# Kernel optimization log

Measured on AMD Instinct MI355X. Metric: run time of the kernel, lower is better.

## Reference

```python
import math
import jax
import jax.numpy as jnp
from jax import lax
import numpy as np

D_MODEL = 1024
BATCH = 4
SEQ = 4096
DEPTH = 4

CTX_LEN = 256
GRID_W = 64
N_MIXERS = 3
N_S5 = (DEPTH + 2) // 3
N_GDN = (DEPTH + 1) // 3
N_NA = DEPTH // 3
EPS = 1e-6
F32 = jnp.float32

S5_WIDTH = D_MODEL
S5_GROUP = 16
S5_GROUPS = S5_WIDTH // S5_GROUP
S5_STATE = 64
S5_DT_MIN = 1e-3
S5_DT_MAX = 1e-1

GDN_HEAD_DIM = 128
GDN_HEADS = D_MODEL // GDN_HEAD_DIM
GDN_WIDTH = GDN_HEADS * GDN_HEAD_DIM
GDN_CONV = 5
GDN_CHUNK = 64

NA_HEAD_DIM = 64
NA_HEADS = D_MODEL // NA_HEAD_DIM
NA_WIDTH = NA_HEADS * NA_HEAD_DIM
NA_KH_MAX = 8
NA_KW = 16


def rmsnorm(x, g):
    xf = x.astype(F32)
    y = xf * lax.rsqrt(jnp.mean(xf * xf, axis=-1, keepdims=True) + EPS)
    return (y * g.astype(F32)).astype(x.dtype)


def l2norm(t):
    return t * lax.rsqrt(jnp.sum(t * t, axis=-1, keepdims=True) + EPS)


def split_heads(t, n_heads):
    b, n, _ = t.shape
    return t.reshape(b, n, n_heads, -1).transpose(0, 2, 1, 3)


def merge_heads(t):
    b, h, n, d = t.shape
    return t.transpose(0, 2, 1, 3).reshape(b, n, h * d)


def adaln(cond, w, b):
    m = jax.nn.silu(cond) @ w + b
    return jnp.split(m, 3, axis=-1)


def s5_discretize(lam_re, lam_im, log_dt, b_re, b_im):
    lr = lam_re.astype(F32)
    li = lam_im.astype(F32)
    dt = jnp.exp(log_dt.astype(F32))[:, None]
    mag = jnp.exp(lr * dt)
    a_re = mag * jnp.cos(li * dt)
    a_im = mag * jnp.sin(li * dt)
    den = lr * lr + li * li
    f_re = ((a_re - 1.0) * lr + a_im * li) / den
    f_im = (a_im * lr - (a_re - 1.0) * li) / den
    br = b_re.astype(F32)
    bi = b_im.astype(F32)
    bb_re = f_re[..., None] * br - f_im[..., None] * bi
    bb_im = f_re[..., None] * bi + f_im[..., None] * br
    return a_re, a_im, bb_re, bb_im


def _complex_affine_combine(e1, e2):
    a1r, a1i, b1r, b1i = e1
    a2r, a2i, b2r, b2i = e2
    ar = a1r * a2r - a1i * a2i
    ai = a1r * a2i + a1i * a2r
    br = a2r * b1r - a2i * b1i + b2r
    bi = a2r * b1i + a2i * b1r + b2i
    return ar, ai, br, bi


def s5_scan(a_re, a_im, bu_re, bu_im, s0_re=None, s0_im=None, reverse=False):
    n = bu_re.shape[0]
    ar = jnp.broadcast_to(a_re[None, None], (n, 1) + a_re.shape)
    ai = jnp.broadcast_to(a_im[None, None], (n, 1) + a_im.shape)
    cum_re, cum_im, s_re, s_im = lax.associative_scan(
        _complex_affine_combine, (ar, ai, bu_re, bu_im), reverse=reverse, axis=0)
    if s0_re is not None:
        s_re, s_im = (s_re + cum_re * s0_re - cum_im * s0_im,
                      s_im + cum_re * s0_im + cum_im * s0_re)
    return s_re, s_im


def s5_group_time_major(u):
    b, n, _ = u.shape
    return u.astype(F32).transpose(1, 0, 2).reshape(n, b, S5_GROUPS, S5_GROUP)


def s5_drive(ug, bb_re, bb_im):
    return (jnp.einsum('tbgc,gpc->tbgp', ug, bb_re),
            jnp.einsum('tbgc,gpc->tbgp', ug, bb_im))


def s5_readout(s_re, s_im, cr, ci):
    return jnp.einsum('tbgp,gcp->tbgc', s_re, cr) - jnp.einsum('tbgp,gcp->tbgc', s_im, ci)


def s5_output(yg, z, glu_w, glu_b, out_w):
    n, b = yg.shape[:2]
    y = yg.reshape(n, b, S5_WIDTH).transpose(1, 0, 2)
    gl = jax.nn.gelu(y)
    ga, gb = jnp.split(gl @ glu_w.astype(F32) + glu_b.astype(F32), 2, axis=-1)
    y = ga * jax.nn.sigmoid(gb) * jax.nn.silu(z.astype(F32))
    return y.astype(z.dtype) @ out_w


def s5_mixer(a_lat, a_ctx, in_w, lam_re, lam_im, log_dt, b_re, b_im, c_re, c_im,
             d_skip, glu_w, glu_b, out_w, need_ctx_out):
    u_l, z_l = jnp.split(a_lat @ in_w, 2, axis=-1)
    u_c, z_c = jnp.split(a_ctx @ in_w, 2, axis=-1)
    ug_l = s5_group_time_major(u_l)
    ug_c = s5_group_time_major(u_c)
    d_g = d_skip.astype(F32).reshape(S5_GROUPS, S5_GROUP)
    y_l = ug_l * d_g
    y_c = ug_c * d_g
    for dr in range(2):
        rev = dr == 1
        a_re, a_im, bb_re, bb_im = s5_discretize(lam_re[dr], lam_im[dr], log_dt[dr], b_re[dr], b_im[dr])
        cr = c_re[dr].astype(F32)
        ci = c_im[dr].astype(F32)
        bc_re, bc_im = s5_drive(ug_c, bb_re, bb_im)
        sc_re, sc_im = s5_scan(a_re, a_im, bc_re, bc_im, reverse=rev)
        last = 0 if rev else -1
        bl_re, bl_im = s5_drive(ug_l, bb_re, bb_im)
        sl_re, sl_im = s5_scan(a_re, a_im, bl_re, bl_im, sc_re[last], sc_im[last], reverse=rev)
        y_l = y_l + s5_readout(sl_re, sl_im, cr, ci)
        if need_ctx_out:
            y_c = y_c + s5_readout(sc_re, sc_im, cr, ci)
    out_l = s5_output(y_l, z_l, glu_w, glu_b, out_w)
    out_c = s5_output(y_c, z_c, glu_w, glu_b, out_w) if need_ctx_out else None
    return out_l, out_c


def short_conv_silu(t, w):
    ch = t.shape[-1]
    k = w.shape[0]
    y = lax.conv_general_dilated(t, w[:, None, :].astype(t.dtype), window_strides=(1,),
                                 padding=[(k // 2, k // 2)],
                                 dimension_numbers=('NWC', 'WIO', 'NWC'),
                                 feature_group_count=ch)
    return jax.nn.silu(y)


def gated_delta_chunked(q, k, v, g, beta, s0):
    bsz, nh, n, dk = q.shape
    dv = v.shape[-1]
    cs = GDN_CHUNK
    nc = n // cs

    def chunks(t):
        return t.reshape((bsz, nh, nc, cs) + t.shape[3:])

    q = chunks(q * dk ** -0.5)
    k = chunks(k)
    v = chunks(v)
    g = jnp.cumsum(chunks(g), axis=-1)
    beta = chunks(beta)
    causal = jnp.tril(jnp.ones((cs, cs), dtype=bool))
    strict = jnp.tril(jnp.ones((cs, cs), dtype=bool), -1)
    decay = jnp.exp(jnp.where(causal, g[..., :, None] - g[..., None, :], -jnp.inf))
    kb = k * beta[..., None]
    lower = jnp.where(strict, jnp.einsum('bhncd,bhnsd->bhncs', kb, k) * decay, 0.0)
    eye = jnp.eye(cs, dtype=F32)
    rhs = jnp.concatenate([v * beta[..., None], kb * jnp.exp(g)[..., None]], axis=-1)
    uw = lax.linalg.triangular_solve(lower + eye, rhs, left_side=True, lower=True,
                                     unit_diagonal=True)
    u = uw[..., :dv]
    w = uw[..., dv:]
    a_qk = jnp.einsum('bhncd,bhnsd->bhncs', q, k) * decay

    def step(state, blk):
        q_i, k_i, u_i, w_i, g_i, a_i = blk
        v_new = u_i - jnp.einsum('bhcd,bhde->bhce', w_i, state)
        o_i = (jnp.einsum('bhcd,bhde->bhce', q_i * jnp.exp(g_i)[..., None], state)
               + jnp.einsum('bhcs,bhse->bhce', a_i, v_new))
        g_last = g_i[..., -1]
        k_dec = k_i * jnp.exp(g_last[..., None] - g_i)[..., None]
        state = state * jnp.exp(g_last)[..., None, None] + jnp.einsum('bhcd,bhce->bhde', k_dec, v_new)
        return state, o_i

    blocks = tuple(jnp.moveaxis(t, 2, 0) for t in (q, k, u, w, g, a_qk))
    state, o = lax.scan(step, s0, blocks)
    o = jnp.moveaxis(o, 0, 2).reshape(bsz, nh, n, dv)
    return state, o


def gdn_project(h, in_w, conv_w, a_log, dt_bias):
    b, n, _ = h.shape
    wd, nh = GDN_WIDTH, GDN_HEADS
    p = h @ in_w
    qkv = short_conv_silu(p[..., :3 * wd], conv_w)
    q, k, v = [split_heads(t, nh).astype(F32) for t in jnp.split(qkv, 3, axis=-1)]
    z = p[..., 3 * wd:4 * wd]
    ab = p[..., 4 * wd:].astype(F32)
    a_raw = ab[..., :2 * nh].reshape(b, n, 2, nh).transpose(2, 0, 3, 1)
    b_raw = ab[..., 2 * nh:].reshape(b, n, 2, nh).transpose(2, 0, 3, 1)
    g = -jnp.exp(a_log.astype(F32))[:, None, :, None] * jax.nn.softplus(
        a_raw + dt_bias.astype(F32)[:, None, :, None])
    beta = jax.nn.sigmoid(b_raw)
    return l2norm(q), l2norm(k), v, z, g, beta


def tflip(t, rev):
    return jnp.flip(t, axis=2) if rev else t


def gdn_output(o, z, norm_g, out_w):
    y = rmsnorm(o.transpose(0, 2, 1, 3), norm_g)
    b, n = z.shape[:2]
    y = y.reshape(b, n, GDN_WIDTH) * jax.nn.silu(z.astype(F32))
    return y.astype(z.dtype) @ out_w


def gdn_mixer(a_lat, a_ctx, in_w, conv_w, a_log, dt_bias, norm_g, out_w, need_ctx_out):
    ql, kl, vl, zl, gl, bl = gdn_project(a_lat, in_w, conv_w, a_log, dt_bias)
    qc, kc, vc, zc, gc, bc = gdn_project(a_ctx, in_w, conv_w, a_log, dt_bias)
    bsz = a_lat.shape[0]
    s0 = jnp.zeros((bsz, GDN_HEADS, GDN_HEAD_DIM, GDN_HEAD_DIM), F32)
    o_l = jnp.zeros_like(vl)
    o_c = jnp.zeros_like(vc)
    for dr in range(2):
        rev = dr == 1
        s_c, oc = gated_delta_chunked(tflip(qc, rev), tflip(kc, rev), tflip(vc, rev),
                                      tflip(gc[dr], rev), tflip(bc[dr], rev), s0)
        _, ol = gated_delta_chunked(tflip(ql, rev), tflip(kl, rev), tflip(vl, rev),
                                    tflip(gl[dr], rev), tflip(bl[dr], rev), s_c)
        o_l = o_l + tflip(ol, rev)
        if need_ctx_out:
            o_c = o_c + tflip(oc, rev)
    out_l = gdn_output(o_l, zl, norm_g, out_w)
    out_c = gdn_output(o_c, zc, norm_g, out_w) if need_ctx_out else None
    return out_l, out_c


def na_mixer(a_lat, a_ctx, in_w, rpb, out_w, need_ctx_out):
    bsz, n, _ = a_lat.shape
    rows = n // GRID_W
    kh = min(NA_KH_MAX, rows)
    scale = NA_HEAD_DIM ** -0.5
    q, k, v, z = jnp.split(a_lat @ in_w, 4, axis=-1)
    qc, kc, vc, zc = jnp.split(a_ctx @ in_w, 4, axis=-1)
    q, k, v = [split_heads(t, NA_HEADS) for t in (q, k, v)]
    qc, kc, vc = [split_heads(t, NA_HEADS) for t in (qc, kc, vc)]
    grid_shape = (bsz, NA_HEADS, rows, GRID_W, NA_HEAD_DIM)
    q_g, k_g, v_g = q.reshape(grid_shape), k.reshape(grid_shape), v.reshape(grid_shape)
    cols = np.arange(GRID_W)
    col_start = np.clip(cols - NA_KW // 2, 0, GRID_W - NA_KW)
    col_idx = col_start[:, None] + np.arange(NA_KW)[None, :]
    col_off = col_idx - cols[:, None] + (NA_KW - 1)
# ... rest of the reference not shown
```

## Files before the change

### kernel.hip

```cpp
#include <hip/hip_runtime.h>
#include <hip/hip_cooperative_groups.h>
#include <cstdio>
namespace cg = cooperative_groups;

typedef unsigned short bf16_t;
typedef __attribute__((ext_vector_type(8))) short bf16x8;
typedef __attribute__((ext_vector_type(4))) short bf16x4;
typedef __attribute__((ext_vector_type(16))) float f32x16;
typedef __attribute__((ext_vector_type(4))) float f32x4;
#define DI __device__ __forceinline__
typedef __attribute__((address_space(3))) unsigned lds_u32;

constexpr int D = 1024;
constexpr int NB = 4;
constexpr int SEQ = 4096;
constexpr int CTX = 256;
constexpr int TPB = SEQ + CTX;
constexpr int NT = NB * TPB;
constexpr int NTHREADS = 256;
constexpr int GDN_R = 8;
constexpr int GDN_NCH = 68;
constexpr int GDN_ROUNDS = (GDN_NCH + GDN_R - 1) / GDN_R;

constexpr size_t MiB = 1024 * 1024;
constexpr size_t UNIT = (size_t)NT * 1024 * 2;
constexpr size_t WS_MOD = 0;
constexpr size_t WS_BAR = 245760;
constexpr size_t WS_HCTX = 262144;
constexpr size_t WS_AB = WS_HCTX + 4 * MiB;
constexpr size_t WS_SST = WS_AB + (size_t)NT * 32 * 4;
constexpr size_t WS_WT = WS_SST + 4 * MiB;
constexpr size_t WT_S5_IN = 0;
constexpr size_t WT_S5_GLU = WT_S5_IN + 4 * MiB;
constexpr size_t WT_S5_OUT = WT_S5_GLU + 4 * MiB;
constexpr size_t WT_S5_APOW = WT_S5_OUT + 2 * MiB;
constexpr size_t WT_S5_BBAR = WT_S5_APOW + 2 * 64 * 17 * 64 * 8;
constexpr size_t WT_S5_KTAB = WT_S5_BBAR + 2 * 64 * 64 * 16 * 8;
constexpr size_t WT_S5_OPT = WT_S5_KTAB + 2 * 64 * 16 * 256 * 4;
constexpr size_t WT_S5_BPT = WT_S5_OPT + (size_t)64 * 256 * 512 * 2;
constexpr size_t WT_S5_END = WT_S5_BPT + (size_t)64 * 256 * 256 * 2;
constexpr size_t WT_G_IN = 0;
constexpr size_t WT_G_OUT = WT_G_IN + (size_t)4352 * 1024 * 2;
constexpr size_t WT_G_HALO = WT_G_OUT + 2 * MiB;
constexpr size_t WT_G_W = WT_G_HALO + (size_t)272 * 4 * 3072 * 2;
constexpr size_t WT_G_AQK = WT_G_W + (size_t)2 * 64 * GDN_R * 64 * 128 * 2;
constexpr size_t WT_G_GC = WT_G_AQK + (size_t)64 * GDN_R * 64 * 64 * 2;
constexpr size_t WT_G_END = WT_G_GC + (size_t)2 * 64 * GDN_R * 64 * 4;
static_assert((size_t)64 * GDN_R * 64 * 64 * 2 <= (size_t)272 * 4 * 3072 * 2, "Aqk set 1 must fit the halo region");
constexpr size_t WT_N_IN = 0;
constexpr size_t WT_N_OUT = 8 * MiB;
constexpr size_t WT_SIZE = (WT_S5_END > WT_G_END ? WT_S5_END : WT_G_END);
constexpr size_t WS_BIG = (WS_WT + WT_SIZE + 255) / 256 * 256;
constexpr size_t WS_END = WS_BIG + 6 * UNIT;
static_assert(WS_END <= 256 * MiB, "workspace too large");

struct Params {
  const float *x, *c, *ctx, *c_ctx, *ada_w, *ada_b, *pre_g, *post_g;
  const float *s5_in_w, *s5_lam_re, *s5_lam_im, *s5_log_dt, *s5_b_re, *s5_b_im, *s5_c_re, *s5_c_im, *s5_d, *s5_glu_w, *s5_glu_b, *s5_out_w;
  const float *gdn_in_w, *gdn_conv_w, *gdn_a_log, *gdn_dt_bias, *gdn_norm_g, *gdn_out_w;
  const float *na_in_w, *na_rpb, *na_out_w;
  float* out;
  unsigned char* ws;
  int ph_lo, ph_hi;
};

DI bf16_t f2bf(float x) { return __builtin_bit_cast(unsigned short, (__bf16)x); }
DI float bf2f(bf16_t b) { return __uint_as_float(((unsigned)b) << 16); }
DI float wsum(float v) {
#pragma unroll
  for (int o = 32; o > 0; o >>= 1) v += __shfl_xor(v, o);
  return v;
}
DI float sigmoidf_(float x) { return __builtin_amdgcn_rcpf(1.f + __expf(-x)); }
DI float siluf_(float x) { return x * __builtin_amdgcn_rcpf(1.f + __expf(-x)); }
DI float geluf_(float x) { float u = 1.5957691216057308f * (x + 0.044715f * x * x * x); return x * __builtin_amdgcn_rcpf(1.f + __expf(-u)); }
DI int crow(int i, int h) { return (i & 3) + 8 * (i >> 2) + 4 * h; }
DI void lds_barrier() { asm volatile("s_waitcnt lgkmcnt(0)" ::: "memory"); __builtin_amdgcn_s_barrier(); asm volatile("" ::: "memory"); }
DI int opaque(int v) { asm volatile("" : "+v"(v)); return v; }
DI int imin(int a, int b) { return a < b ? a : b; }
DI int imax(int a, int b) { return a > b ? a : b; }


#define XB_TMO      128
#define XB_XCNT(j)  (256  + 64 * (j))
#define XB_XSUB(j)  (1280 + 64 * (j))
#define XB_XGEN(j)  (2304 + 64 * (j))
#define XB_TOP      3328
#define XB_TOPGEN   3392
#define XCD_BAR_WORDS 3456
#define XB_SPIN_CAP (1u << 18)
#define LAS __attribute__((address_space(3)))
DI unsigned xb_ld(unsigned* p)              { return __hip_atomic_load(p, __ATOMIC_RELAXED, __HIP_MEMORY_SCOPE_AGENT); }
DI unsigned xb_add(unsigned* p, unsigned v) { return __hip_atomic_fetch_add(p, v, __ATOMIC_RELAXED, __HIP_MEMORY_SCOPE_AGENT); }
DI unsigned xb_xcc_id() { return (unsigned)__builtin_amdgcn_s_getreg((3 << 11) | 20) & 0xFu; }
#define XB_SPIN(cond, bar) do { unsigned _sp = 0; while (cond) { __builtin_amdgcn_s_sleep(1); \
// ... 347 lines not shown
#pragma unroll
    for (int mi = 0; mi < 2; ++mi)
#pragma unroll
      for (int ni = 0; ni < 2; ++ni)
#pragma unroll
        for (int i = 0; i < 16; ++i) acc[mi][ni][i] = 0.f;
#define STAGE1(KT, BUF, p) { \
        const int q = p * 256 + tid; \
        const int row = q >> 3, pc = q & 7; \
        const int c = pc ^ ((row >> 1) & 7); \
        const int grow = imin(tm * 128 + row, g.M - 1); \
        const int k = (KT) * 64 + c * 8; \
        const bf16_t* pa; \
        if (k < g.K1) pa = g.A + (long)bt * g.a_bs + (long)grow * g.a_rs + (long)(k >> 4) * g.a_kbs + (k & 15); \
        else { const int k2 = k - g.K1; pa = g.A2 + (long)bt * g.a2_bs + (long)grow * g.a2_rs + (long)(k2 >> 4) * g.a2_kbs + (k2 & 15); } \
        const bf16_t* pb = g.Bt + (long)bt * g.b_bs + (long)(tn * 128 + row) * g.K + k; \
        __builtin_amdgcn_global_load_lds((const unsigned*)pa, (lds_u32*)(sA + (BUF) * 8192 + q * 8), 16, 0, 0); \
        __builtin_amdgcn_global_load_lds((const unsigned*)pb, (lds_u32*)(sB + (BUF) * 8192 + q * 8), 16, 0, 0); }
#define STAGE(KT, BUF) { STAGE1(KT, BUF, 0) STAGE1(KT, BUF, 1) STAGE1(KT, BUF, 2) STAGE1(KT, BUF, 3) }
#define COMPUTE(BUF) { \
      const int ra0_ = wm * 64 + (lane & 31), ra1_ = ra0_ + 32, rb0_ = wn * 64 + (lane & 31), rb1_ = rb0_ + 32; \
      _Pragma("unroll") for (int ks = 0; ks < 4; ++ks) { \
        const int c = ks * 2 + (lane >> 5); \
        bf16x8 af0 = *(const bf16x8*)(sA + (BUF) * 8192 + ra0_ * 64 + ((c ^ ((ra0_ >> 1) & 7)) << 3)); \
        bf16x8 af1 = *(const bf16x8*)(sA + (BUF) * 8192 + ra1_ * 64 + ((c ^ ((ra1_ >> 1) & 7)) << 3)); \
        bf16x8 bf0 = *(const bf16x8*)(sB + (BUF) * 8192 + rb0_ * 64 + ((c ^ ((rb0_ >> 1) & 7)) << 3)); \
        bf16x8 bf1 = *(const bf16x8*)(sB + (BUF) * 8192 + rb1_ * 64 + ((c ^ ((rb1_ >> 1) & 7)) << 3)); \
        acc[0][0] = __builtin_amdgcn_mfma_f32_32x32x16_bf16(af0, bf0, acc[0][0], 0, 0, 0); \
        acc[0][1] = __builtin_amdgcn_mfma_f32_32x32x16_bf16(af0, bf1, acc[0][1], 0, 0, 0); \
        acc[1][0] = __builtin_amdgcn_mfma_f32_32x32x16_bf16(af1, bf0, acc[1][0], 0, 0, 0); \
        acc[1][1] = __builtin_amdgcn_mfma_f32_32x32x16_bf16(af1, bf1, acc[1][1], 0, 0, 0); \
      } }
    lds_barrier();
    STAGE(0, 0);
    asm volatile("s_waitcnt vmcnt(0)" ::: "memory");
    lds_barrier();
    for (int kt = 0; kt < nk; kt += 2) {
      STAGE(kt + 1, 1);
      COMPUTE(0);
      asm volatile("s_waitcnt vmcnt(0)" ::: "memory");
      lds_barrier();
      if (kt + 2 < nk) STAGE(kt + 2, 0);
      COMPUTE(1);
      asm volatile("s_waitcnt vmcnt(0)" ::: "memory");
      lds_barrier();
    }
#undef STAGE
#undef STAGE1
#undef COMPUTE
    gemm_epilogue(g, bt, tm * 128 + wm * 64, tn * 128 + wn * 64, acc);
  }
}

DI void gemm_phase_wide(const Gemm& g, unsigned char* smem) {
  bf16_t* sA = (bf16_t*)smem;
  bf16_t* sB = sA + 2 * 128 * 32;
  const int ntm = g.M / 128, ntn = g.N / 256, nk = g.K / 32;
  const int tiles = ntm * ntn;
  const int xcd = blockIdx.x & 7, loc = blockIdx.x >> 3, nloc = gridDim.x >> 3;
  const int t_lo = (int)((long)tiles * xcd / 8), t_hi = (int)((long)tiles * (xcd + 1) / 8);
  for (int tile = t_lo + loc; tile < t_hi; tile += nloc) {
    const int tid = opaque((int)threadIdx.x), lane = tid & 63, w = tid >> 6, wm = w >> 1, wn = w & 1;
    int tm = tile / ntn, tn = tile % ntn;
    if (ntm == 136) {
      const int li = tile - t_lo;
      const int band = li / (8 * ntn), idx = li - band * 8 * ntn;
      int row, col;
      if (band < 2) {
        const int nb = ntn >> 3, fullt = nb << 6;
        if (idx < fullt) { row = (idx & 63) >> 3; col = (idx >> 6) * 8 + (idx & 7); }
        else { const int wr = ntn - 8 * nb, i2 = idx - fullt; row = i2 / wr; col = 8 * nb + i2 % wr; }
      } else { row = 0; col = idx; }
      if (band == 1) col = ntn - 1 - col;
      tm = xcd * 17 + band * 8 + row; tn = col;
    }
    f32x16 accL[2][2], accR[2][2];
#pragma unroll
    for (int mi = 0; mi < 2; ++mi)
#pragma unroll
      for (int ni = 0; ni < 2; ++ni)
#pragma unroll
        for (int i = 0; i < 16; ++i) { accL[mi][ni][i] = 0.f; accR[mi][ni][i] = 0.f; }
#define WSTAGE_A(KT, BUF, p) { \
        const int q = p * 256 + tid; const int row = q >> 2, pc = q & 3; \
        const int c = pc ^ ((row >> 2) & 3); \
        const bf16_t* pa = g.A + (long)(tm * 128 + row) * g.a_rs + (KT) * 32 + c * 8; \
        __builtin_amdgcn_global_load_lds((const unsigned*)pa, (lds_u32*)(sA + (BUF) * 4096 + q * 8), 16, 0, 0); }
#define WSTAGE_B(KT, BUF, p) { \
        const int q = p * 256 + tid; const int row = q >> 2, pc = q & 3; \
        const int c = pc ^ ((row >> 2) & 3); \
        const bf16_t* pb = g.Bt + (long)(tn * 256 + row) * g.K + (KT) * 32 + c * 8; \
        __builtin_amdgcn_global_load_lds((const unsigned*)pb, (lds_u32*)(sB + (BUF) * 8192 + q * 8), 16, 0, 0); }
#define WSTAGE(KT, BUF) { WSTAGE_A(KT, BUF, 0) WSTAGE_A(KT, BUF, 1) WSTAGE_B(KT, BUF, 0) WSTAGE_B(KT, BUF, 1) WSTAGE_B(KT, BUF, 2) WSTAGE_B(KT, BUF, 3) }
#define WFRAG(S, BUFOFF, ROW, C) (*(const bf16x8*)((S) + (BUFOFF) + (ROW) * 32 + (((C) ^ (((ROW) >> 2) & 3)) << 3)))
#define WCOMPUTE(BUF) { \
      const int ra_ = wm * 64 + (lane & 31), rb_ = wn * 128 + (lane & 31); \
      _Pragma("unroll") for (int ks = 0; ks < 2; ++ks) { \
        const int c = ks * 2 + (lane >> 5); \
        bf16x8 a0 = WFRAG(sA, (BUF) * 4096, ra_, c), a1 = WFRAG(sA, (BUF) * 4096, ra_ + 32, c); \
        bf16x8 b0 = WFRAG(sB, (BUF) * 8192, rb_, c), b1 = WFRAG(sB, (BUF) * 8192, rb_ + 32, c); \
        bf16x8 b2 = WFRAG(sB, (BUF) * 8192, rb_ + 64, c), b3 = WFRAG(sB, (BUF) * 8192, rb_ + 96, c); \
        accL[0][0] = __builtin_amdgcn_mfma_f32_32x32x16_bf16(a0, b0, accL[0][0], 0, 0, 0); \
        accL[0][1] = __builtin_amdgcn_mfma_f32_32x32x16_bf16(a0, b1, accL[0][1], 0, 0, 0); \
        accR[0][0] = __builtin_amdgcn_mfma_f32_32x32x16_bf16(a0, b2, accR[0][0], 0, 0, 0); \
        accR[0][1] = __builtin_amdgcn_mfma_f32_32x32x16_bf16(a0, b3, accR[0][1], 0, 0, 0); \
        accL[1][0] = __builtin_amdgcn_mfma_f32_32x32x16_bf16(a1, b0, accL[1][0], 0, 0, 0); \
        accL[1][1] = __builtin_amdgcn_mfma_f32_32x32x16_bf16(a1, b1, accL[1][1], 0, 0, 0); \
        accR[1][0] = __builtin_amdgcn_mfma_f32_32x32x16_bf16(a1, b2, accR[1][0], 0, 0, 0); \
        accR[1][1] = __builtin_amdgcn_mfma_f32_32x32x16_bf16(a1, b3, accR[1][1], 0, 0, 0); \
      } }
    lds_barrier();
    WSTAGE(0, 0);
    asm volatile("s_waitcnt vmcnt(0)" ::: "memory");
    lds_barrier();
    for (int kt = 0; kt < nk; kt += 2) {
      WSTAGE(kt + 1, 1);
      WCOMPUTE(0);
      asm volatile("s_waitcnt vmcnt(0)" ::: "memory");
      lds_barrier();
      if (kt + 2 < nk) WSTAGE(kt + 2, 0);
      WCOMPUTE(1);
      asm volatile("s_waitcnt vmcnt(0)" ::: "memory");
      lds_barrier();
    }
#undef WSTAGE
#undef WSTAGE_A
#undef WSTAGE_B
#undef WFRAG
#undef WCOMPUTE
    gemm_epilogue(g, 0, tm * 128 + wm * 64, tn * 256 + wn * 128, accL);
    gemm_epilogue(g, 0, tm * 128 + wm * 64, tn * 256 + wn * 128 + 64, accR);
  }
}

DI Gemm gemm_plain(const bf16_t* A, const bf16_t* Bt, int M, int N, int K, int epi, void* C, long ldc) {
  Gemm g{};
  g.A = A; g.a_rs = K; g.a_kbs = 16; g.a_bs = 0; g.A2 = A; g.K1 = K; g.a2_rs = K; g.a2_kbs = 16; g.a2_bs = 0;
  g.Bt = Bt; g.b_bs = 0; g.M = M; g.N = N; g.K = K; g.batch = 1; g.epi = epi; g.C = C; g.ldc = ldc; g.c_bs = 0;
  return g;
}

DI void sincos_red(double ang, float& s, float& c) {
  const double twopi = 6.283185307179586476925286766559;
  double t = ang / twopi; t = t - rint(t);
  float x = (float)(t * twopi);
  s = sinf(x); c = cosf(x);
}
DI void s5_pre_a(const Params& P, int j) {
  float2* apow = (float2*)(P.ws + WS_WT + WT_S5_APOW);
  float2* bbar = (float2*)(P.ws + WS_WT + WT_S5_BBAR);
  for (int id = blockIdx.x * 256 + opaque((int)threadIdx.x); id < 2 * 64 * 64; id += gridDim.x * 256) {
    const int d = id >> 12, g = (id >> 6) & 63, p = id & 63;
    const int base = ((j * 2 + d) * 64 + g);
    const double lr = P.s5_lam_re[base * 64 + p], li = P.s5_lam_im[base * 64 + p];
    const double dt = (double)expf(P.s5_log_dt[base]);
    float are = 1.f, aim = 0.f;
    for (int k = 0; k <= 16; ++k) {
      float mag = expf((float)(k * lr * dt)); float s, c; sincos_red(k * li * dt, s, c);
      apow[((d * 64 + g) * 17 + k) * 64 + p] = make_float2(mag * c, mag * s);
      if (k == 1) { are = mag * c; aim = mag * s; }
    }
    const float lrf = (float)lr, lif = (float)li;
    const float den = lrf * lrf + lif * lif;
    const float fre = ((are - 1.f) * lrf + aim * lif) / den, fim = (aim * lrf - (are - 1.f) * lif) / den;
    for (int c = 0; c < 16; ++c) {
      float br = P.s5_b_re[(size_t)(base * 64 + p) * 16 + c], bi = P.s5_b_im[(size_t)(base * 64 + p) * 16 + c];
      bbar[((d * 64 + g) * 64 + p) * 16 + c] = make_float2(fre * br - fim * bi, fre * bi + fim * br);
    }
  }
}
DI void s5_pre_b(const Params& P, int j) {
  const float2* apow = (const float2*)(P.ws + WS_WT + WT_S5_APOW);
  const float2* bbar = (const float2*)(P.ws + WS_WT + WT_S5_BBAR);
  float* ktab = (float*)(P.ws + WS_WT + WT_S5_KTAB);
  bf16_t* opt = (bf16_t*)(P.ws + WS_WT + WT_S5_OPT);
  bf16_t* bpt = (bf16_t*)(P.ws + WS_WT + WT_S5_BPT);
  const int gt = blockIdx.x * 256 + opaque((int)threadIdx.x), gn = gridDim.x * 256;
  for (int id = gt; id < 2 * 64 * 16 * 256; id += gn) {
    const int c2 = id & 15, c = (id >> 4) & 15, k = (id >> 8) & 15, g = (id >> 12) & 63, d = id >> 18;
    const int base = ((j * 2 + d) * 64 + g);
    const float* cr = P.s5_c_re + (size_t)(base * 16 + c) * 64;
    const float* ci = P.s5_c_im + (size_t)(base * 16 + c) * 64;
    float s = 0.f;
    for (int p = 0; p < 64; ++p) {
      float2 a = apow[((d * 64 + g) * 17 + k) * 64 + p];
      float2 b = bbar[((d * 64 + g) * 64 + p) * 16 + c2];
      float xr = cr[p] * a.x - ci[p] * a.y, xi = cr[p] * a.y + ci[p] * a.x;
// ... 143 lines not shown
#pragma unroll
    for (int kk = 0; kk < 2; ++kk) qf[kk] = *(const bf16x8*)(Pb + (size_t)qtok * 4096 + hd * 64 + kk * 32 + lg * 8);
    float m = -1e30f, lsum = 0.f;
    f32x4 O[4];
#pragma unroll
    for (int dt = 0; dt < 4; ++dt) O[dt] = f32x4{0.f, 0.f, 0.f, 0.f};
    const int wq = w0 + lq;
    const int start = imin(imax(wq - 8, 0), 48);
    uint4 rk0, rk1, rk2, rk3, rv0, rv1, rv2, rv3;
    const bf16_t* vrow = Vt + (size_t)((b * 16 + hd) * 64) * TPB;
#define NA_LOAD1(p, RK, RV, STEP) { \
      const int e = tid + p * 256; \
      const int key = e >> 3, part = e & 7; \
      const int ktok = (STEP) < 4 ? (b * TPB + CTX + (r0 + (STEP) * 2 + (key >> 6)) * 64 + (key & 63)) : (b * TPB + ((STEP) - 4) * 128 + key); \
      RK = *(const uint4*)(Pb + (size_t)ktok * 4096 + 1024 + hd * 64 + part * 8); \
      const int d = e >> 4, seg = e & 15; \
      const int vpos = (STEP) < 4 ? (CTX + (r0 + (STEP) * 2 + (seg >> 3)) * 64 + (seg & 7) * 8) : (((STEP) - 4) * 128 + seg * 8); \
      RV = *(const uint4*)(vrow + (size_t)d * TPB + vpos); }
#define NA_LOAD(STEP) { NA_LOAD1(0, rk0, rv0, STEP) NA_LOAD1(1, rk1, rv1, STEP) NA_LOAD1(2, rk2, rv2, STEP) NA_LOAD1(3, rk3, rv3, STEP) }
#define NA_STORE1(p, RK, RV) { \
      const int e = tid + p * 256; \
      *(uint4*)(sK + (e >> 3) * 72 + (e & 7) * 8) = RK; \
      *(uint4*)(sV + (e >> 4) * 136 + (e & 15) * 8) = RV; }
#define NA_STORE() { NA_STORE1(0, rk0, rv0) NA_STORE1(1, rk1, rv1) NA_STORE1(2, rk2, rv2) NA_STORE1(3, rk3, rv3) }
    NA_LOAD(s_lo);
    for (int step = s_lo; step < 6; ++step) {
      __syncthreads();
      NA_STORE();
      __syncthreads();
      if (step + 1 < 6) NA_LOAD(step + 1);
      if (step < 4) na_step<true>(sK, sV, qf, m, lsum, O, rpb, hd, r, r0, step, cs, wq, start, lq, lg);
      else na_step<false>(sK, sV, qf, m, lsum, O, rpb, hd, r, r0, step, cs, wq, start, lq, lg);
    }
#undef NA_LOAD
#undef NA_LOAD1
#undef NA_STORE
#undef NA_STORE1
    lsum += __shfl_xor(lsum, 16); lsum += __shfl_xor(lsum, 32);
    const float inv = 1.f / lsum;
#pragma unroll
    for (int dt = 0; dt < 4; ++dt) {
      const int dcol = hd * 64 + dt * 16 + lg * 4;
      bf16x4 z4 = *(const bf16x4*)(Pb + (size_t)qtok * 4096 + 3072 + dcol);
      bf16x4 o4;
#pragma unroll
      for (int e = 0; e < 4; ++e) o4[e] = (short)f2bf(O[dt][e] * inv * siluf_(bf2f((bf16_t)z4[e])));
      *(bf16x4*)(Y + (size_t)qtok * D + dcol) = o4;
    }
  }
}

DI int gdn_pos(int s, int dir) { return dir == 0 ? s : (s < CTX ? CTX - 1 - s : (TPB + CTX - 1) - s); }

DI void gdn_conv(const Params& P, bf16_t* __restrict__ Pb, const bf16_t* __restrict__ Hb) {
  for (int item = blockIdx.x; item < 272 * 24; item += gridDim.x) {
    const int tid = opaque((int)threadIdx.x), cp = tid & 63, tq = tid >> 6;
    const int tile = item / 24, slab = item % 24;
    const int ch = slab * 128 + cp * 2;
    const int tok0 = tile * 64;
    const int seg_first = ((tok0 % TPB) == 0) || ((tok0 % TPB) == CTX);
    const int seg_last = (((tok0 + 64) % TPB) == 0) || (((tok0 + 64) % TPB) == CTX);
    float v0[20], v1[20];
#pragma unroll
    for (int i = 0; i < 20; ++i) {
      const int lr = tq * 16 + i - 2;
      unsigned u = 0;
      if (lr >= 0 && lr < 64) u = *(const unsigned*)(Pb + (size_t)(tok0 + lr) * 4096 + ch);
      else if (lr < 0) { if (!seg_first) u = *(const unsigned*)(Hb + ((size_t)(tile - 1) * 4 + 2 + (lr + 2)) * 3072 + ch); }
      else { if (!seg_last) u = *(const unsigned*)(Hb + ((size_t)(tile + 1) * 4 + (lr - 64)) * 3072 + ch); }
      v0[i] = __uint_as_float(u << 16); v1[i] = __uint_as_float(u & 0xffff0000u);
    }
    float w0[5], w1[5];
#pragma unroll
    for (int j = 0; j < 5; ++j) { w0[j] = P.gdn_conv_w[j * 3072 + ch]; w1[j] = P.gdn_conv_w[j * 3072 + ch + 1]; }
    __syncthreads();
#pragma unroll
    for (int i = 0; i < 16; ++i) {
      float y0 = 0.f, y1 = 0.f;
#pragma unroll
      for (int j = 0; j < 5; ++j) { y0 += w0[j] * v0[i + j]; y1 += w1[j] * v1[i + j]; }
      y0 = siluf_(y0); y1 = siluf_(y1);
      if (slab < 16) {
        float ss = wsum(y0 * y0 + y1 * y1);
        float rn = rsqrtf(ss + 1e-6f);
        y0 *= rn; y1 *= rn;
      }
      unsigned o = (unsigned)f2bf(y0) | ((unsigned)f2bf(y1) << 16);
      *(unsigned*)(Pb + (size_t)(tok0 + tq * 16 + i) * 4096 + ch) = o;
    }
    __syncthreads();
  }
}

DI void gdn_prep(const Params& P, const bf16_t* __restrict__ Pb, const float* __restrict__ AB, bf16_t* __restrict__ Ob, int c_lo, int c_hi, int set, unsigned* ctr, unsigned char* smem) {
  bf16_t* sK = (bf16_t*)smem;
  bf16_t* sQ = sK + 64 * 136;
  bf16_t* sV = sQ + 64 * 136;
  float* sL = (float*)(sV + 64 * 136);
  float* sG = sL + 64 * 68;
  float* sBt = sG + 64;
  bf16_t* Wb = (bf16_t*)(P.ws + WS_WT + WT_G_W) + (size_t)set * 512 * 8192;
  bf16_t* Aq = (bf16_t*)(P.ws + WS_WT + (set ? WT_G_HALO : WT_G_AQK));
  float* Gc = (float*)(P.ws + WS_WT + WT_G_GC) + set * 512 * 64;
  int* s_item = (int*)(sBt + 64);
  const int nc = c_hi - c_lo;
  for (;;) {
    __syncthreads();
    if (threadIdx.x == 0) *s_item = (int)atomicAdd(ctr, 1u);
    __syncthreads();
    const int item = *s_item;
    if (item >= 64 * nc) break;
    const int tid = opaque((int)threadIdx.x), lane = tid & 63, w = tid >> 6;
    const int chain = item % 64, lc = item / 64;
    const int cidx = c_lo + lc;
    const int b = chain >> 4, hd = (chain >> 1) & 7, dir = chain & 1;
    const int slot = chain * GDN_R + lc;
    bf16_t* Ub = Ob + (((size_t)(dir * 32 + b * 8 + hd)) * TPB + cidx * 64) * 128;
    __syncthreads();
#pragma unroll
    for (int p = 0; p < 4; ++p) {
      const int e = tid + p * 256; const int row = e >> 4, kc = (e & 15) * 8;
      const int tok = b * TPB + gdn_pos(cidx * 64 + row, dir);
      const bf16_t* src = Pb + (size_t)tok * 4096 + hd * 128 + kc;
      *(uint4*)(sQ + row * 136 + kc) = *(const uint4*)(src);
      *(uint4*)(sK + row * 136 + kc) = *(const uint4*)(src + 1024);
      *(uint4*)(sV + row * 136 + kc) = *(const uint4*)(src + 2048);
    }
    if (tid < 64) {
      const int tok = b * TPB + gdn_pos(cidx * 64 + tid, dir);
      const float araw = AB[(size_t)tok * 32 + dir * 8 + hd] + P.gdn_dt_bias[dir * 8 + hd];
      const float sp = araw > 20.f ? araw : log1pf(__expf(araw));
      float gl = -__expf(P.gdn_a_log[dir * 8 + hd]) * sp;
      const float beta = sigmoidf_(AB[(size_t)tok * 32 + 16 + dir * 8 + hd]);
#pragma unroll
      for (int o = 1; o < 64; o <<= 1) { float t = __shfl_up(gl, o); if (lane >= o) gl += t; }
      sG[tid] = gl; sBt[tid] = beta; sBt[68 + tid] = beta * __expf(gl);
      Gc[slot * 64 + tid] = gl;
    }
    __syncthreads();
    {
      const int mi = w >> 1, ni = w & 1, r = lane & 31, h = lane >> 5;
// ... 258 lines not shown
  unsigned char* wt = P.ws + WS_WT;
  switch (sub) {
    case 0: {
      for (int rep_ = 0; rep_ < NREP(6); ++rep_) s5_pre_c(P, j);
      Gemm g = gemm_plain(A, (const bf16_t*)(wt + WT_S5_IN), NT, 2048, 1024, EPI_BF16, Pb, 2048);
      for (int rep_ = 0; rep_ < NREP(0); ++rep_) gemm_phase(g, smem);
    } break;
    case 1: {
      Gemm g{};
      g.A = Pb; g.a_rs = 16 * 2048; g.a_kbs = 2048; g.a_bs = 16; g.A2 = Pb; g.a2_rs = g.a_rs; g.a2_kbs = g.a_kbs; g.a2_bs = 16; g.K1 = 256;
      g.Bt = (const bf16_t*)(wt + WT_S5_BPT); g.b_bs = 256 * 256; g.M = 1088; g.N = 256; g.K = 256; g.batch = 64; g.epi = EPI_F32;
      g.C = Sloc; g.ldc = 256; g.c_bs = 1088 * 256;
      for (int rep_ = 0; rep_ < NREP(0); ++rep_) gemm_phase(g, smem);
    } break;
    case 2: for (int rep_ = 0; rep_ < NREP(3); ++rep_) s5_carry(P, Sloc, Sin); break;
    case 3: {
      Gemm g{};
      g.A = Pb; g.a_rs = 16 * 2048; g.a_kbs = 2048; g.a_bs = 16; g.K1 = 256;
      g.A2 = Sin; g.a2_rs = 256; g.a2_kbs = 16; g.a2_bs = 1088 * 256;
      g.Bt = (const bf16_t*)(wt + WT_S5_OPT); g.b_bs = 256 * 512; g.M = 1088; g.N = 256; g.K = 512; g.batch = 64; g.epi = EPI_S5Y;
      g.C = Y1;
      for (int rep_ = 0; rep_ < NREP(0); ++rep_) gemm_phase(g, smem);
    } break;
    case 4: {
      Gemm g = gemm_plain(Y1, (const bf16_t*)(wt + WT_S5_GLU), NT, 2048, 1024, EPI_GLU, Y2, 1024);
      g.zsrc = Pb; g.bias = P.s5_glu_b + j * 2048;
      for (int rep_ = 0; rep_ < NREP(0); ++rep_) gemm_phase(g, smem);
    } break;
    case 5: {
      Gemm g = gemm_plain(Y2, (const bf16_t*)(wt + WT_S5_OUT), NT, 1024, 1024, EPI_F32, O, 1024);
      for (int rep_ = 0; rep_ < NREP(0); ++rep_) gemm_phase(g, smem);
    } break;
    default: break;
  }
}
DI void s5_convert(const Params& P, int j, float* lds) {
  unsigned char* wt = P.ws + WS_WT;
  convert_wt(P.s5_in_w + (size_t)j * 1024 * 2048, 1024, 2048, 2048, (bf16_t*)(wt + WT_S5_IN), 0, lds);
  convert_wt(P.s5_glu_w + (size_t)j * 1024 * 2048, 1024, 2048, 2048, (bf16_t*)(wt + WT_S5_GLU), 1, lds);
  convert_wt(P.s5_out_w + (size_t)j * 1024 * 1024, 1024, 1024, 1024, (bf16_t*)(wt + WT_S5_OUT), 0, lds);
}

DI void run_phase(const Params& P, int ph, unsigned char* smem) {
  unsigned char* big = P.ws + WS_BIG;
  unsigned char* wt = P.ws + WS_WT;
  float* lds = (float*)smem;
  if (ph == 0) { for (int rep_ = 0; rep_ < NREP(6); ++rep_) { adaln_phase(P, lds); s5_convert(P, 0, lds); s5_pre_a(P, 0); } return; }
  if (ph == 1) { for (int rep_ = 0; rep_ < NREP(6); ++rep_) { adaln_reduce(P); s5_pre_b(P, 0); } return; }
  if (ph == 2) { ew_phase(P, -1, 0, nullptr, (bf16_t*)(big + 5 * UNIT)); return; }
  if (ph >= L0_BASE && ph < E1_PH) { s5_layer_phase(P, 0, ph - L0_BASE, smem); return; }
  if (ph == E1_PH) {
    ew_phase(P, 0, 1, (const float*)(big + 3 * UNIT), (bf16_t*)(big + 5 * UNIT));
    for (int rep_ = 0; rep_ < NREP(6); ++rep_) {
    convert_wt(P.gdn_in_w, 1024, 4128, 4352, (bf16_t*)(wt + WT_G_IN), 0, lds);
    convert_wt(P.gdn_out_w, 1024, 1024, 1024, (bf16_t*)(wt + WT_G_OUT), 0, lds); }
    return;
  }
  if (ph >= L1_BASE && ph < E2_PH) {
    const int sub = ph - L1_BASE;
    bf16_t* Pb = (bf16_t*)big;
    bf16_t* A = (bf16_t*)(big + 5 * UNIT);
    bf16_t* Ob = (bf16_t*)(big + 4 * UNIT);
    float* AB = (float*)(P.ws + WS_AB);
    bf16_t* Hb = (bf16_t*)(wt + WT_G_HALO);
    if (sub == 0) {
      Gemm g = gemm_plain(A, (const bf16_t*)(wt + WT_G_IN), NT, 4352, 1024, EPI_GDNIN, Pb, 4096);
      g.C2 = AB; g.C3 = Hb;
      gemm_phase_wide(g, smem);
    } else if (sub == 1) {
      gdn_conv(P, Pb, Hb);
    } else if (sub < 3 + GDN_ROUNDS) {
      unsigned* ctr = (unsigned*)(P.ws + WS_BAR) + XCD_BAR_WORDS;
      const int rd = sub - 3;
      if (rd >= 0) { const int c_lo = rd * GDN_R, c_hi = imin(GDN_NCH, c_lo + GDN_R); gdn_chain(P, Pb, Ob, c_lo, c_hi, rd & 1, smem); }
      const int pr = rd + 1;
      if (pr < GDN_ROUNDS) { const int c_lo = pr * GDN_R, c_hi = imin(GDN_NCH, c_lo + GDN_R); gdn_prep(P, Pb, AB, Ob, c_lo, c_hi, pr & 1, ctr + pr * 16, smem); }
    } else if (sub == 3 + GDN_ROUNDS) {
      for (int rep_ = 0; rep_ < NREP(6); ++rep_) gdn_post(P, Pb, Ob, Pb, 4096);
    } else {
      Gemm g = gemm_plain(Pb, (const bf16_t*)(wt + WT_G_OUT), NT, 1024, 1024, EPI_F32, (float*)(big + 4 * UNIT), 1024);
      g.a_rs = 4096; g.a2_rs = 4096;
      for (int rep_ = 0; rep_ < NREP(0); ++rep_) gemm_phase(g, smem);
    }
    return;
  }
  if (ph == E2_PH) {
    ew_phase(P, 1, 2, (const float*)(big + 4 * UNIT), (bf16_t*)(big));
    for (int rep_ = 0; rep_ < NREP(6); ++rep_) {
    convert_wt(P.na_in_w, 1024, 4096, 4096, (bf16_t*)(wt + WT_N_IN), 0, lds);
    convert_wt(P.na_out_w, 1024, 1024, 1024, (bf16_t*)(wt + WT_N_OUT), 0, lds); }
    return;
  }
  if (ph >= L2_BASE && ph < E3_PH) {
    const int sub = ph - L2_BASE;
    bf16_t* A = (bf16_t*)big;
    bf16_t* Pb = (bf16_t*)(big + 1 * UNIT);
    bf16_t* Vt = (bf16_t*)(big + 5 * UNIT);
    bf16_t* Y1 = (bf16_t*)big;
    float* O = (float*)(big + 1 * UNIT);
    if (sub == 0) {
      Gemm g = gemm_plain(A, (const bf16_t*)(wt + WT_N_IN), NT, 4096, 1024, EPI_NAIN, Pb, 4096);
      g.C2 = Vt;
      gemm_phase_wide(g, smem);
    } else if (sub == 1) {
      for (int rep_ = 0; rep_ < NREP(1); ++rep_) na_attn(P, Pb, Vt, Y1, smem);
    } else {
      Gemm g = gemm_plain(Y1, (const bf16_t*)(wt + WT_N_OUT), NT, 1024, 1024, EPI_F32, O, 1024);
      for (int rep_ = 0; rep_ < NREP(0); ++rep_) gemm_phase(g, smem);
    }
    return;
  }
  if (ph == E3_PH) {
    ew_phase(P, 2, 3, (const float*)(big + 1 * UNIT), (bf16_t*)(big + 5 * UNIT));
    for (int rep_ = 0; rep_ < NREP(6); ++rep_) { s5_convert(P, 1, lds); s5_pre_a(P, 1); }
    return;
  }
  if (ph == PB3_PH) { for (int rep_ = 0; rep_ < NREP(6); ++rep_) s5_pre_b(P, 1); return; }
  if (ph >= L3_BASE && ph < E4_PH) { s5_layer_phase(P, 1, ph - L3_BASE, smem); return; }
  if (ph == E4_PH) { ew_phase(P, 3, -1, (const float*)(big + 3 * UNIT), nullptr); return; }
}

#ifndef NO_MEGA
__global__ void __launch_bounds__(NTHREADS, 2) mega(Params P) {
  extern __shared__ __attribute__((aligned(16))) unsigned char smem[];
  __shared__ uint4 xb_words;
  cg::grid_group grid = cg::this_grid();
  if (threadIdx.x == 0) xb_words = make_uint4(0u, 0u, 0u, 0u);
  __syncthreads();
  XcdBarrier xb = xcd_barrier_post((unsigned*)(P.ws + WS_BAR), (volatile LAS unsigned*)&xb_words);
  if (P.ph_lo < 0) grid.sync();
  for (int ph = P.ph_lo; ph < P.ph_hi; ++ph) {
    run_phase(P, ph, smem);
    if (ph + 1 < P.ph_hi) { xcd_barrier(xb); if (DUP_MASK & 32) xcd_barrier(xb); }
  }
}

#ifndef MULTI_LAUNCH
#define MULTI_LAUNCH 0
#endif

extern "C" void kernel_launch(void* const* d_in, const int* in_sizes, int n_in, void* d_out, int out_size, void* d_ws, size_t ws_size, hipStream_t stream) {
  static int grid_blocks = 0;
  if (!grid_blocks) {
    int dev = 0, cus = 0, per_cu = 0;
    hipGetDevice(&dev);
    hipDeviceGetAttribute(&cus, hipDeviceAttributeMultiprocessorCount, dev);
    hipFuncSetAttribute((const void*)mega, hipFuncAttributeMaxDynamicSharedMemorySize, GEMM_LDS_BYTES);
    hipOccupancyMaxActiveBlocksPerMultiprocessor(&per_cu, (const void*)mega, NTHREADS, GEMM_LDS_BYTES);
    if (per_cu > 2) per_cu = 2;
    if (per_cu < 1) per_cu = 1;
    grid_blocks = cus * per_cu;
    if (ws_size < WS_END) fprintf(stderr, "kernel_launch: workspace too small: %zu < %zu\n", ws_size, (size_t)WS_END);
  }
  Params p{};
  const float** f = (const float**)&p;
  for (int i = 0; i < 29; ++i) f[i] = (const float*)d_in[i];
// ... 16 lines not shown
```

Baseline: 2.874 ms.

## Drop wide GEMM path, shrink GDN input padding, vectorise GDN conv

Removes the 128x256 wide-tile GEMM and routes the GDN and NA input projections through the standard 128x128 gemm_phase. The GDN input weight padding shrinks from 4352 to 4224 columns, so fewer wasted output columns are computed. The depthwise conv now handles 8 channels per thread with 16-byte loads and stores, and its per-head L2 norm reduces with a few shuffles instead of a full wave sum. Smaller tiles give less operand reuse per tile but finer load balance. The shuffle reduction also changes the norm grouping, which has to match 128-wide heads.

```diff
diff --git a/kernel.hip b/kernel.hip
--- a/kernel.hip
+++ b/kernel.hip
@@ -40,7 +40,7 @@
 constexpr size_t WT_S5_BPT = WT_S5_OPT + (size_t)64 * 256 * 512 * 2;
 constexpr size_t WT_S5_END = WT_S5_BPT + (size_t)64 * 256 * 256 * 2;
 constexpr size_t WT_G_IN = 0;
-constexpr size_t WT_G_OUT = WT_G_IN + (size_t)4352 * 1024 * 2;
+constexpr size_t WT_G_OUT = WT_G_IN + (size_t)4224 * 1024 * 2;
 constexpr size_t WT_G_HALO = WT_G_OUT + 2 * MiB;
 constexpr size_t WT_G_W = WT_G_HALO + (size_t)272 * 4 * 3072 * 2;
 constexpr size_t WT_G_AQK = WT_G_W + (size_t)2 * 64 * GDN_R * 64 * 128 * 2;
@@ -494,87 +494,6 @@
   }
 }
 
-DI void gemm_phase_wide(const Gemm& g, unsigned char* smem) {
-  bf16_t* sA = (bf16_t*)smem;
-  bf16_t* sB = sA + 2 * 128 * 32;
-  const int ntm = g.M / 128, ntn = g.N / 256, nk = g.K / 32;
-  const int tiles = ntm * ntn;
-  const int xcd = blockIdx.x & 7, loc = blockIdx.x >> 3, nloc = gridDim.x >> 3;
-  const int t_lo = (int)((long)tiles * xcd / 8), t_hi = (int)((long)tiles * (xcd + 1) / 8);
-  for (int tile = t_lo + loc; tile < t_hi; tile += nloc) {
-    const int tid = opaque((int)threadIdx.x), lane = tid & 63, w = tid >> 6, wm = w >> 1, wn = w & 1;
-    int tm = tile / ntn, tn = tile % ntn;
-    if (ntm == 136) {
-      const int li = tile - t_lo;
-      const int band = li / (8 * ntn), idx = li - band * 8 * ntn;
-      int row, col;
-      if (band < 2) {
-        const int nb = ntn >> 3, fullt = nb << 6;
-        if (idx < fullt) { row = (idx & 63) >> 3; col = (idx >> 6) * 8 + (idx & 7); }
-        else { const int wr = ntn - 8 * nb, i2 = idx - fullt; row = i2 / wr; col = 8 * nb + i2 % wr; }
-      } else { row = 0; col = idx; }
-      if (band == 1) col = ntn - 1 - col;
-      tm = xcd * 17 + band * 8 + row; tn = col;
-    }
-    f32x16 accL[2][2], accR[2][2];
-#pragma unroll
-    for (int mi = 0; mi < 2; ++mi)
-#pragma unroll
-      for (int ni = 0; ni < 2; ++ni)
-#pragma unroll
-        for (int i = 0; i < 16; ++i) { accL[mi][ni][i] = 0.f; accR[mi][ni][i] = 0.f; }
-#define WSTAGE_A(KT, BUF, p) { \
-        const int q = p * 256 + tid; const int row = q >> 2, pc = q & 3; \
-        const int c = pc ^ ((row >> 2) & 3); \
-        const bf16_t* pa = g.A + (long)(tm * 128 + row) * g.a_rs + (KT) * 32 + c * 8; \
-        __builtin_amdgcn_global_load_lds((const unsigned*)pa, (lds_u32*)(sA + (BUF) * 4096 + q * 8), 16, 0, 0); }
-#define WSTAGE_B(KT, BUF, p) { \
-        const int q = p * 256 + tid; const int row = q >> 2, pc = q & 3; \
-        const int c = pc ^ ((row >> 2) & 3); \
-        const bf16_t* pb = g.Bt + (long)(tn * 256 + row) * g.K + (KT) * 32 + c * 8; \
-        __builtin_amdgcn_global_load_lds((const unsigned*)pb, (lds_u32*)(sB + (BUF) * 8192 + q * 8), 16, 0, 0); }
-#define WSTAGE(KT, BUF) { WSTAGE_A(KT, BUF, 0) WSTAGE_A(KT, BUF, 1) WSTAGE_B(KT, BUF, 0) WSTAGE_B(KT, BUF, 1) WSTAGE_B(KT, BUF, 2) WSTAGE_B(KT, BUF, 3) }
-#define WFRAG(S, BUFOFF, ROW, C) (*(const bf16x8*)((S) + (BUFOFF) + (ROW) * 32 + (((C) ^ (((ROW) >> 2) & 3)) << 3)))
-#define WCOMPUTE(BUF) { \
-      const int ra_ = wm * 64 + (lane & 31), rb_ = wn * 128 + (lane & 31); \
-      _Pragma("unroll") for (int ks = 0; ks < 2; ++ks) { \
-        const int c = ks * 2 + (lane >> 5); \
-        bf16x8 a0 = WFRAG(sA, (BUF) * 4096, ra_, c), a1 = WFRAG(sA, (BUF) * 4096, ra_ + 32, c); \
-        bf16x8 b0 = WFRAG(sB, (BUF) * 8192, rb_, c), b1 = WFRAG(sB, (BUF) * 8192, rb_ + 32, c); \
-        bf16x8 b2 = WFRAG(sB, (BUF) * 8192, rb_ + 64, c), b3 = WFRAG(sB, (BUF) * 8192, rb_ + 96, c); \
-        accL[0][0] = __builtin_amdgcn_mfma_f32_32x32x16_bf16(a0, b0, accL[0][0], 0, 0, 0); \
-        accL[0][1] = __builtin_amdgcn_mfma_f32_32x32x16_bf16(a0, b1, accL[0][1], 0, 0, 0); \
-        accR[0][0] = __builtin_amdgcn_mfma_f32_32x32x16_bf16(a0, b2, accR[0][0], 0, 0, 0); \
-        accR[0][1] = __builtin_amdgcn_mfma_f32_32x32x16_bf16(a0, b3, accR[0][1], 0, 0, 0); \
-        accL[1][0] = __builtin_amdgcn_mfma_f32_32x32x16_bf16(a1, b0, accL[1][0], 0, 0, 0); \
-        accL[1][1] = __builtin_amdgcn_mfma_f32_32x32x16_bf16(a1, b1, accL[1][1], 0, 0, 0); \
-        accR[1][0] = __builtin_amdgcn_mfma_f32_32x32x16_bf16(a1, b2, accR[1][0], 0, 0, 0); \
-        accR[1][1] = __builtin_amdgcn_mfma_f32_32x32x16_bf16(a1, b3, accR[1][1], 0, 0, 0); \
-      } }
-    lds_barrier();
-    WSTAGE(0, 0);
-    asm volatile("s_waitcnt vmcnt(0)" ::: "memory");
-    lds_barrier();
-    for (int kt = 0; kt < nk; kt += 2) {
-      WSTAGE(kt + 1, 1);
-      WCOMPUTE(0);
-      asm volatile("s_waitcnt vmcnt(0)" ::: "memory");
-      lds_barrier();
-      if (kt + 2 < nk) WSTAGE(kt + 2, 0);
-      WCOMPUTE(1);
-      asm volatile("s_waitcnt vmcnt(0)" ::: "memory");
-      lds_barrier();
-    }
-#undef WSTAGE
-#undef WSTAGE_A
-#undef WSTAGE_B
-#undef WFRAG
-#undef WCOMPUTE
-    gemm_epilogue(g, 0, tm * 128 + wm * 64, tn * 256 + wn * 128, accL);
-    gemm_epilogue(g, 0, tm * 128 + wm * 64, tn * 256 + wn * 128 + 64, accR);
-  }
-}
-
 DI Gemm gemm_plain(const bf16_t* A, const bf16_t* Bt, int M, int N, int K, int epi, void* C, long ldc) {
   Gemm g{};
   g.A = A; g.a_rs = K; g.a_kbs = 16; g.a_bs = 0; g.A2 = A; g.K1 = K; g.a2_rs = K; g.a2_kbs = 16; g.a2_bs = 0;
@@ -824,41 +743,58 @@
 
 DI int gdn_pos(int s, int dir) { return dir == 0 ? s : (s < CTX ? CTX - 1 - s : (TPB + CTX - 1) - s); }
 
+DI unsigned u4c(const uint4& u, int k) { return k == 0 ? u.x : (k == 1 ? u.y : (k == 2 ? u.z : u.w)); }
 DI void gdn_conv(const Params& P, bf16_t* __restrict__ Pb, const bf16_t* __restrict__ Hb) {
-  for (int item = blockIdx.x; item < 272 * 24; item += gridDim.x) {
-    const int tid = opaque((int)threadIdx.x), cp = tid & 63, tq = tid >> 6;
-    const int tile = item / 24, slab = item % 24;
-    const int ch = slab * 128 + cp * 2;
+  for (int item = blockIdx.x; item < 272 * 6; item += gridDim.x) {
+    const int tid = opaque((int)threadIdx.x), c8 = tid & 63, tq = tid >> 6;
+    const int tile = item / 6, slab = item % 6;
+    const int ch = slab * 512 + c8 * 8;
     const int tok0 = tile * 64;
     const int seg_first = ((tok0 % TPB) == 0) || ((tok0 % TPB) == CTX);
     const int seg_last = (((tok0 + 64) % TPB) == 0) || (((tok0 + 64) % TPB) == CTX);
-    float v0[20], v1[20];
+    uint4 raw[20];
 #pragma unroll
     for (int i = 0; i < 20; ++i) {
       const int lr = tq * 16 + i - 2;
-      unsigned u = 0;
-      if (lr >= 0 && lr < 64) u = *(const unsigned*)(Pb + (size_t)(tok0 + lr) * 4096 + ch);
-      else if (lr < 0) { if (!seg_first) u = *(const unsigned*)(Hb + ((size_t)(tile - 1) * 4 + 2 + (lr + 2)) * 3072 + ch); }
-      else { if (!seg_last) u = *(const unsigned*)(Hb + ((size_t)(tile + 1) * 4 + (lr - 64)) * 3072 + ch); }
-      v0[i] = __uint_as_float(u << 16); v1[i] = __uint_as_float(u & 0xffff0000u);
-    }
-    float w0[5], w1[5];
-#pragma unroll
-    for (int j = 0; j < 5; ++j) { w0[j] = P.gdn_conv_w[j * 3072 + ch]; w1[j] = P.gdn_conv_w[j * 3072 + ch + 1]; }
+      uint4 u = make_uint4(0u, 0u, 0u, 0u);
+      if (lr >= 0 && lr < 64) u = *(const uint4*)(Pb + (size_t)(tok0 + lr) * 4096 + ch);
+      else if (lr < 0) { if (!seg_first) u = *(const uint4*)(Hb + ((size_t)(tile - 1) * 4 + 2 + (lr + 2)) * 3072 + ch); }
+      else { if (!seg_last) u = *(const uint4*)(Hb + ((size_t)(tile + 1) * 4 + (lr - 64)) * 3072 + ch); }
+      raw[i] = u;
+    }
+    float w[5][8];
+#pragma unroll
+    for (int j = 0; j < 5; ++j) {
+      const float4 a = *(const float4*)(P.gdn_conv_w + j * 3072 + ch), b = *(const float4*)(P.gdn_conv_w + j * 3072 + ch + 4);
+      w[j][0] = a.x; w[j][1] = a.y; w[j][2] = a.z; w[j][3] = a.w; w[j][4] = b.x; w[j][5] = b.y; w[j][6] = b.z; w[j][7] = b.w;
+    }
     __syncthreads();
 #pragma unroll
     for (int i = 0; i < 16; ++i) {
-      float y0 = 0.f, y1 = 0.f;
-#pragma unroll
-      for (int j = 0; j < 5; ++j) { y0 += w0[j] * v0[i + j]; y1 += w1[j] * v1[i + j]; }
-      y0 = siluf_(y0); y1 = siluf_(y1);
-      if (slab < 16) {
-        float ss = wsum(y0 * y0 + y1 * y1);
-        float rn = rsqrtf(ss + 1e-6f);
-        y0 *= rn; y1 *= rn;
-      }
-      unsigned o = (unsigned)f2bf(y0) | ((unsigned)f2bf(y1) << 16);
-      *(unsigned*)(Pb + (size_t)(tok0 + tq * 16 + i) * 4096 + ch) = o;
+      float y[8];
+#pragma unroll
+      for (int e = 0; e < 8; ++e) {
+        float acc = 0.f;
+#pragma unroll
+        for (int j = 0; j < 5; ++j) {
+          const unsigned d = u4c(raw[i + j], e >> 1);
+          const float v = (e & 1) ? __uint_as_float(d & 0xffff0000u) : __uint_as_float(d << 16);
+          acc += w[j][e] * v;
+        }
+        y[e] = siluf_(acc);
+      }
+      if (slab < 4) {
+        float ss = 0.f;
+#pragma unroll
+        for (int e = 0; e < 8; ++e) ss += y[e] * y[e];
+        ss += __shfl_xor(ss, 1); ss += __shfl_xor(ss, 2); ss += __shfl_xor(ss, 4); ss += __shfl_xor(ss, 8);
+        const float rn = rsqrtf(ss + 1e-6f);
+#pragma unroll
+        for (int e = 0; e < 8; ++e) y[e] *= rn;
+      }
+      uint4 o;
+      o.x = pack2bf(y[0], y[1]); o.y = pack2bf(y[2], y[3]); o.z = pack2bf(y[4], y[5]); o.w = pack2bf(y[6], y[7]);
+      *(uint4*)(Pb + (size_t)(tok0 + tq * 16 + i) * 4096 + ch) = o;
     }
     __syncthreads();
   }
@@ -1223,7 +1159,7 @@
   if (ph == E1_PH) {
     ew_phase(P, 0, 1, (const float*)(big + 3 * UNIT), (bf16_t*)(big + 5 * UNIT));
     for (int rep_ = 0; rep_ < NREP(6); ++rep_) {
-    convert_wt(P.gdn_in_w, 1024, 4128, 4352, (bf16_t*)(wt + WT_G_IN), 0, lds);
+    convert_wt(P.gdn_in_w, 1024, 4128, 4224, (bf16_t*)(wt + WT_G_IN), 0, lds);
     convert_wt(P.gdn_out_w, 1024, 1024, 1024, (bf16_t*)(wt + WT_G_OUT), 0, lds); }
     return;
   }
@@ -1235,9 +1171,9 @@
     float* AB = (float*)(P.ws + WS_AB);
     bf16_t* Hb = (bf16_t*)(wt + WT_G_HALO);
     if (sub == 0) {
-      Gemm g = gemm_plain(A, (const bf16_t*)(wt + WT_G_IN), NT, 4352, 1024, EPI_GDNIN, Pb, 4096);
+      Gemm g = gemm_plain(A, (const bf16_t*)(wt + WT_G_IN), NT, 4224, 1024, EPI_GDNIN, Pb, 4096);
       g.C2 = AB; g.C3 = Hb;
-      gemm_phase_wide(g, smem);
+      for (int rep_ = 0; rep_ < NREP(0); ++rep_) gemm_phase(g, smem);
     } else if (sub == 1) {
       gdn_conv(P, Pb, Hb);
     } else if (sub < 3 + GDN_ROUNDS) {
@@ -1272,7 +1208,7 @@
     if (sub == 0) {
       Gemm g = gemm_plain(A, (const bf16_t*)(wt + WT_N_IN), NT, 4096, 1024, EPI_NAIN, Pb, 4096);
       g.C2 = Vt;
-      gemm_phase_wide(g, smem);
+      for (int rep_ = 0; rep_ < NREP(0); ++rep_) gemm_phase(g, smem);
     } else if (sub == 1) {
       for (int rep_ = 0; rep_ < NREP(1); ++rep_) na_attn(P, Pb, Vt, Y1, smem);
     } else {
```

New measurement: 2.849 ms. No clear change (-0.9%).
